# Kernel optimization log

Measured on AMD Instinct MI355X. Metric: run time of the kernel, lower is better.

Reference implementation:

```python
import jax, jax.numpy as jnp
from jax import lax
import numpy as np

D_MODEL = 1024
BATCH = 16
SEQ = 256
DEPTH = 4
DEC_BATCH = 8
DEC_SEQ = 2048
PAST_LEN = 256

GRID_W = 64
N_EVEN = (DEPTH + 1) // 2
N_ODD = DEPTH // 2
D_FF = 4 * D_MODEL
EPS = 1e-6
ROPE_BASE = 10000.0
CHUNK = 64
Q_BLOCK = 128
H_A = 4
DK_A = 64
DV_A = 128
GATE_RANK = 16
GATE_NORM = 16.0
H_B = 4
DK_B = 64
DV_B = 128
H_C = 8
Q_LORA = 256
KV_LORA = 256
QK_NOPE = 128
QK_ROPE = 64
V_HEAD_C = 128
A_QK = H_A * DK_A
A_V = H_A * DV_A
B_QK = H_B * DK_B
B_V = H_B * DV_B
EVEN_SPLITS = (A_QK, A_QK, A_V, A_V, 2 * GATE_RANK, B_QK, B_QK, B_V, B_V)
EVEN_IN = 2 * A_QK + 2 * A_V + 2 * GATE_RANK + 2 * B_QK + 2 * B_V
EVEN_OUT = A_V + B_V
ODD_SPLITS = (Q_LORA, KV_LORA, QK_ROPE)
ODD_IN = Q_LORA + KV_LORA + QK_ROPE


def rms_norm(x, g=None):
    xf = x.astype(jnp.float32)
    y = xf * lax.rsqrt(jnp.mean(jnp.square(xf), axis=-1, keepdims=True) + EPS)
    if g is not None:
        y = y * g.astype(jnp.float32)
    return y.astype(x.dtype)


def split_cols(x, sizes):
    return jnp.split(x, np.cumsum(sizes)[:-1].tolist(), axis=-1)


def ada_mod(cond, w_ada, b_ada):
    m = jnp.einsum('bd,de->be', jax.nn.silu(cond), w_ada) + b_ada
    return jnp.split(m[:, None, :], 6, axis=-1)


def pre_norm_mod(x, g, shift, scale):
    return rms_norm(x, g) * (1.0 + scale) + shift


def post_norm_residual(x, y, g, gate):
    return x + gate * rms_norm(y, g)


def sq_relu_mlp(h, w1, w2):
    u = jax.nn.relu(jnp.einsum('bld,df->blf', h, w1))
    return jnp.einsum('blf,fd->bld', jnp.square(u), w2)


def axial_rope(rows, rot_dim):
    row = jnp.repeat(jnp.arange(rows), GRID_W).astype(jnp.float32)
    col = jnp.tile(jnp.arange(GRID_W), rows).astype(jnp.float32)
    n_freq = rot_dim // 4
    inv = ROPE_BASE ** (-jnp.arange(n_freq, dtype=jnp.float32) / n_freq)
    ang = jnp.concatenate([row[:, None] * inv, col[:, None] * inv], axis=-1)
    return jnp.cos(ang), jnp.sin(ang)


def apply_rope(x, cos, sin):
    half = x.shape[-1] // 2
    xf = x.astype(jnp.float32)
    x1, x2 = xf[..., :half], xf[..., half:]
    c, s = cos[None, :, None, :], sin[None, :, None, :]
    return jnp.concatenate([x1 * c - x2 * s, x1 * s + x2 * c], axis=-1).astype(x.dtype)


def chunked_gated_scan(q, k, v, log_a, s0):
    nb, L, H, _ = q.shape
    dv = v.shape[-1]
    n = L // CHUNK

    def to_chunks(t):
        t = t.astype(jnp.float32).reshape(nb, n, CHUNK, H, t.shape[-1])
        return jnp.transpose(t, (1, 0, 3, 2, 4))

    qc, kc, vc, gc = to_chunks(q), to_chunks(k), to_chunks(v), to_chunks(log_a)
    causal_in_chunk = jnp.tril(jnp.ones((CHUNK, CHUNK), dtype=bool))

    def step(S, inp):
        qi, ki, vi, gi = inp
        b = jnp.cumsum(gi, axis=2)
        b_last = b[:, :, -1:, :]
        q_dec = qi * jnp.exp(b)
        k_inv = ki * jnp.exp(-b)
        a = jnp.where(causal_in_chunk, jnp.einsum('bhik,bhjk->bhij', q_dec, k_inv), 0.0)
        o = jnp.einsum('bhik,bhkv->bhiv', q_dec, S) + jnp.einsum('bhij,bhjv->bhiv', a, vi)
        k_up = ki * jnp.exp(b_last - b)
        S_new = jnp.exp(b_last[:, :, 0, :])[..., None] * S + jnp.einsum('bhjk,bhjv->bhkv', k_up, vi)
        return S_new, o

    S_fin, oc = lax.scan(step, s0.astype(jnp.float32), (qc, kc, vc, gc))
    o = jnp.transpose(oc, (1, 0, 3, 2, 4)).reshape(nb, L, H, dv)
    return o.astype(q.dtype), S_fin


def bidir_scan(q, k, v, log_a_fwd, log_a_bwd, s_fwd, s_bwd):
    flip = lambda t: jnp.flip(t, axis=1)
    o_f, S_f = chunked_gated_scan(q, k, v, log_a_fwd, s_fwd)
    o_b, S_b = chunked_gated_scan(flip(q), flip(k), flip(v), flip(log_a_bwd), s_bwd)
    return o_f + flip(o_b), S_f, S_b


def even_mixer(h, w_in, w_gk2, b_gk2, gla_norm, ret_decay, w_out, s_gla, s_ret, rope):
    nb, L, _ = h.shape
    proj = jnp.einsum('bld,de->ble', h, w_in)
    qa, ka, va, ga, gk_lr, qb, kb, vb, gb = split_cols(proj, EVEN_SPLITS)
    qa = qa.reshape(nb, L, H_A, DK_A) * DK_A ** -0.5
    ka = ka.reshape(nb, L, H_A, DK_A)
    va = va.reshape(nb, L, H_A, DV_A)
    gate_pre = jnp.einsum('bldr,drk->bldk', gk_lr.reshape(nb, L, 2, GATE_RANK), w_gk2) + b_gk2
    log_a = (jax.nn.log_sigmoid(gate_pre.astype(jnp.float32)) / GATE_NORM).reshape(nb, L, 2, H_A, DK_A)
    o_a, sa_f, sa_b = bidir_scan(qa, ka, va, log_a[:, :, 0], log_a[:, :, 1], s_gla[:, 0], s_gla[:, 1])
    o_a = rms_norm(o_a, gla_norm).reshape(nb, L, A_V) * jax.nn.silu(ga)
    qb = qb.reshape(nb, L, H_B, DK_B)
    kb = kb.reshape(nb, L, H_B, DK_B) * DK_B ** -0.5
    vb = vb.reshape(nb, L, H_B, DV_B)
    if rope is not None:
        qb, kb = apply_rope(qb, *rope), apply_rope(kb, *rope)
    log_g = -jnp.exp(ret_decay.astype(jnp.float32))
    g_f = jnp.broadcast_to(log_g[0][:, None], (nb, L, H_B, DK_B))
    g_b = jnp.broadcast_to(log_g[1][:, None], (nb, L, H_B, DK_B))
    o_b, sb_f, sb_b = bidir_scan(qb, kb, vb, g_f, g_b, s_ret[:, 0], s_ret[:, 1])
    o_b = rms_norm(o_b).reshape(nb, L, B_V) * jax.nn.silu(gb)
    y = jnp.einsum('ble,ed->bld', jnp.concatenate([o_a, o_b], axis=-1), w_out)
    return y, jnp.stack([sa_f, sa_b], axis=1), jnp.stack([sb_f, sb_b], axis=1)


def blocked_attention(q, k, v):
    nb, Lq, H, dq = q.shape
    dv = v.shape[-1]
    scale = dq ** -0.5
    kf, vf = k.astype(jnp.float32), v.astype(jnp.float32)
    qblocks = jnp.moveaxis(q.reshape(nb, Lq // Q_BLOCK, Q_BLOCK, H, dq), 1, 0)

    def one_block(qi):
        s = jnp.einsum('bqhd,bkhd->bhqk', qi.astype(jnp.float32), kf) * scale
        p = jax.nn.softmax(s, axis=-1)
        return jnp.einsum('bhqk,bkhv->bqhv', p, vf).astype(q.dtype)

    out = lax.map(one_block, qblocks)
    return jnp.moveaxis(out, 0, 1).reshape(nb, Lq, H, dv)


def mla_expand(ckv, kpe, w_kv_b, rope):
    nb, L, _ = ckv.shape
    kv = jnp.einsum('blr,re->ble', ckv, w_kv_b).reshape(nb, L, H_C, QK_NOPE + V_HEAD_C)
    k_pe = kpe[:, :, None, :]
    if rope is not None:
        k_pe = apply_rope(k_pe, *rope)
    k = jnp.concatenate([kv[..., :QK_NOPE], jnp.broadcast_to(k_pe, (nb, L, H_C, QK_ROPE))], axis=-1)
    return k, kv[..., QK_NOPE:]


def mla_mixer(h, w_in, q_a_norm, w_q_b, kv_a_norm, w_kv_b, w_out, rope, ckv_ctx=None, kpe_ctx=None):
    nb, L, _ = h.shape
    q_lat, ckv, kpe = split_cols(jnp.einsum('bld,de->ble', h, w_in), ODD_SPLITS)
    q = jnp.einsum('blr,re->ble', rms_norm(q_lat, q_a_norm), w_q_b).reshape(nb, L, H_C, QK_NOPE + QK_ROPE)
    ckv = rms_norm(ckv, kv_a_norm)
    k, v = mla_expand(ckv, kpe, w_kv_b, rope)
    if rope is not None:
        q = jnp.concatenate([q[..., :QK_NOPE], apply_rope(q[..., QK_NOPE:], *rope)], axis=-1)
    if ckv_ctx is not None:
        k_c, v_c = mla_expand(ckv_ctx, kpe_ctx, w_kv_b, None)
        k = jnp.concatenate([k_c, k], axis=1)
        v = jnp.concatenate([v_c, v], axis=1)
    o = blocked_attention(q, k, v)
    y = jnp.einsum('ble,ed->bld', o.reshape(nb, L, H_C * V_HEAD_C), w_out)
    return y, ckv, kpe


def setup_inputs(seed: int = 0) -> dict:
    key = jax.random.key(seed)
    ks = iter(jax.random.split(key, 32))
    nrm = lambda shape, scale: jax.random.normal(next(ks), shape, jnp.float32) * scale
    gain = lambda shape: 1.0 + nrm(shape, 0.05)
    decay_init = jnp.log(-jnp.log1p(-(2.0 ** (-5.0 - jnp.arange(H_B, dtype=jnp.float32)))))
    return {
        'x_prompt': nrm((BATCH, SEQ, D_MODEL), 1.0),
        'x_sample': nrm((DEC_BATCH, DEC_SEQ, D_MODEL), 1.0),
        'cache_ckv': nrm((DEC_BATCH, N_ODD, PAST_LEN, KV_LORA), 1.0),
        'cache_kpe': nrm((DEC_BATCH, N_ODD, PAST_LEN, QK_ROPE), 1.0),
        'state_gla': nrm((DEC_BATCH, N_EVEN, 2, H_A, DK_A, DV_A), 1.0),
        'state_ret': nrm((DEC_BATCH, N_EVEN, 2, H_B, DK_B, DV_B), 1.0),
        'c': nrm((DEC_BATCH, D_MODEL), 1.0),
        'c_ctx': nrm((D_MODEL,), 1.0),
        'w_ada': nrm((DEPTH, D_MODEL, 6 * D_MODEL), 0.5 * D_MODEL ** -0.5),
        'b_ada': nrm((DEPTH, 6 * D_MODEL), 0.02),
        'norm_mix_pre': gain((DEPTH, D_MODEL)),
        'norm_mix_post': gain((DEPTH, D_MODEL)),
        'norm_mlp_pre': gain((DEPTH, D_MODEL)),
        'norm_mlp_post': gain((DEPTH, D_MODEL)),
        'w_in_even': nrm((N_EVEN, D_MODEL, EVEN_IN), D_MODEL ** -0.5),
        'w_gk2': nrm((N_EVEN, 2, GATE_RANK, A_QK), GATE_RANK ** -0.5),
        'b_gk2': nrm((N_EVEN, 2, A_QK), 0.1),
        'gla_norm': gain((N_EVEN, DV_A)),
        'ret_decay': decay_init + nrm((N_EVEN, 2, H_B), 0.05),
        'w_out_even': nrm((N_EVEN, EVEN_OUT, D_MODEL), EVEN_OUT ** -0.5),
        'w_in_odd': nrm((N_ODD, D_MODEL, ODD_IN), D_MODEL ** -0.5),
        'q_a_norm': gain((N_ODD, Q_LORA)),
        'w_q_b': nrm((N_ODD, Q_LORA, H_C * (QK_NOPE + QK_ROPE)), Q_LORA ** -0.5),
        'kv_a_norm': gain((N_ODD, KV_LORA)),
        'w_kv_b': nrm((N_ODD, KV_LORA, H_C * (QK_NOPE + V_HEAD_C)), KV_LORA ** -0.5),
        'w_out_odd': nrm((N_ODD, H_C * V_HEAD_C, D_MODEL), (H_C * V_HEAD_C) ** -0.5),
        'w_mlp1': nrm((DEPTH, D_MODEL, D_FF), D_MODEL ** -0.5),
        'w_mlp2': nrm((DEPTH, D_FF, D_MODEL), D_FF ** -0.5),
    }


def reference(x_prompt, x_sample, cache_ckv, cache_kpe, state_gla, state_ret, c, c_ctx,
              w_ada, b_ada, norm_mix_pre, norm_mix_post, norm_mlp_pre, norm_mlp_post,
              w_in_even, w_gk2, b_gk2, gla_norm, ret_decay, w_out_even,
              w_in_odd, q_a_norm, w_q_b, kv_a_norm, w_kv_b, w_out_odd,
              w_mlp1, w_mlp2):
    n_lat = x_sample.shape[1]
    rows = n_lat // GRID_W
    rope_ret = axial_rope(rows, DK_B)
    rope_mla = axial_rope(rows, QK_ROPE)
    nb_ctx = x_prompt.shape[0]
    zero_gla = jnp.zeros((nb_ctx, 2, H_A, DK_A, DV_A), jnp.float32)
    zero_ret = jnp.zeros((nb_ctx, 2, H_B, DK_B, DV_B), jnp.float32)

    xc, xl = x_prompt, x_sample
    new_ckv, new_kpe, new_gla, new_ret = [], [], [], []
    for l in range(DEPTH):
        i = l // 2
        sh1c, sc1c, gt1c, sh2c, sc2c, gt2c = ada_mod(c_ctx[None, :], w_ada[l], b_ada[l])
        sh1l, sc1l, gt1l, sh2l, sc2l, gt2l = ada_mod(c, w_ada[l], b_ada[l])
        hc = pre_norm_mod(xc, norm_mix_pre[l], sh1c, sc1c)
        hl = pre_norm_mod(xl, norm_mix_pre[l], sh1l, sc1l)
# ... rest of the reference not shown
```

## Files before the change

kernel.hip:

```cpp
#include <hip/hip_runtime.h>
#include <hip/hip_bf16.h>
#include <cstdio>
#include <cstdint>
namespace pg8 {
#define PG8_LAS __attribute__((address_space(3)))
typedef unsigned short bf16_t;
typedef short bf16x8 __attribute__((ext_vector_type(8)));
typedef float f32x4 __attribute__((ext_vector_type(4)));
typedef unsigned u32x4 __attribute__((ext_vector_type(4)));
constexpr int BM = 256, BK = 64, HALF = 128, HTB = HALF * BK * 2  , STAGE_BYTES = 8 * HTB, NXCD = 8, WGM = 8;

__host__ __device__ __forceinline__ int lds_byte(int r, int c) { const int st = (r >> 4) * 2 + (c >> 5), rr = r & 15, cc = c & 31, ob = rr * 64 + cc * 2; return st * 1024 + (ob ^ (((ob >> 9) & 1) << 5)); }
__host__ __device__ __forceinline__ void stage_rc(int b, int& R, int& C) { const int st = b / 1024, sb = b % 1024, swz = sb ^ (((sb >> 9) & 1) << 5); R = (st >> 1) * 16 + swz / 64; C = (st & 1) * 32 + (swz % 64) / 2; }
__host__ __device__ __forceinline__ int perm32(int rho) { const int n = rho >> 4, i = rho & 15; return 8 * (i >> 2) + 4 * n + (i & 3); }

struct Unit { int pm, pn, ks, kt0, nt; };
struct Gemm { const bf16_t* A; const bf16_t* Bt; int M, N, K; };

struct StaticOrder {
    int nM, nN, nwg, G, c, ntk;
    __host__ __device__ void init(int M, int N, int G_, int c_, int K) { nM = M / BM; nN = N / BM; nwg = nM * nN; G = G_; c = c_; ntk = K / BK; }
    __host__ __device__ bool next(int i, Unit& u) const {
        const long L = (long)i * G + c; if (L >= nwg) return false;
        int wgid = (int)L; { const int q = nwg / NXCD, r = nwg % NXCD, xcd = wgid % NXCD, off = wgid / NXCD; wgid = (xcd < r ? xcd * (q + 1) : r * (q + 1) + (xcd - r) * q) + off; }
// ... 363 lines not shown
__device__ __forceinline__ const void* ldp(LAS unsigned char* lds, int i) {
    const volatile LAS unsigned* p = (const volatile LAS unsigned*)(lds + LDS_PT) + 2 * i;
    const unsigned lo = __builtin_amdgcn_readfirstlane(p[0]), hi = __builtin_amdgcn_readfirstlane(p[1]);
    return (const void*)(const GAS void*)(((unsigned long long)hi << 32) | lo);
}
#define PIN(i) ((const float*)ldp(F.lds, (i)))
#define POUT ((float*)ldp(F.lds, 28))
#define PWS ((unsigned char*)ldp(F.lds, 29))

__device__ __forceinline__ void p0_transpose_item(const float* W, int K, int N, bf16* WT, int kb, int n0, int dn0, LAS float* scr, int lane) {
    const int k0 = 64 * kb;
#pragma unroll 8
    for (int i = 0; i < 32; ++i) { const int kk = 2 * i + (lane >> 5); scr[kk * 33 + (lane & 31)] = W[(size_t)(k0 + kk) * N + n0 + (lane & 31)]; }
    LDS_WAIT(); asm volatile("" ::: "memory");
    const int c = lane & 7;
#pragma unroll
    for (int j = 0; j < 4; ++j) { const int n = (lane >> 3) + 8 * j; const LAS float* s = scr + (8 * c) * 33 + n;
        v4u o; o.x = pk2(s[0 * 33], s[1 * 33]); o.y = pk2(s[2 * 33], s[3 * 33]); o.z = pk2(s[4 * 33], s[5 * 33]); o.w = pk2(s[6 * 33], s[7 * 33]);
        *(GAS v4u*)(WT + (size_t)(dn0 + n) * K + k0 + 8 * c) = o; }
    LDS_WAIT(); asm volatile("" ::: "memory");
}
__device__ __forceinline__ int even_col_map(int n0) { return n0 < 1536 ? n0 : (n0 < 1568 ? 3072 + (n0 - 1536) : n0 - 32); }

__device__ __forceinline__ void p0_prologue(Frame& F, const Params& P) {
    unsigned char* ws = PWS;
    LAS float* scr = (LAS float*)(F.lds + F.wave * 16384);
    const int gw = F.vcu * NWAVES + F.wave, NGW = F.G * NWAVES;
    {
        LAS float* S = (LAS float*)(F.lds);
        LAS float* R = (LAS float*)(F.lds + 40960);
        { const float* cp_ = PIN(I_C); const float* cc_ = PIN(I_CCTX);
          for (int i = F.tid; i < 9 * 1024; i += 512) { const int n = i >> 10, d = i & 1023; const float cv = n < 8 ? cp_[n * 1024 + d] : cc_[d]; S[i] = siluf(cv); } }
        const float* wada_ = PIN(I_WADA); const float* bada_ = PIN(I_BADA);
        __syncthreads();
        for (int u = F.vcu; u < 256; u += F.G) {
            const int l = u >> 6, cb = (u & 63) * 96;
            if (F.tid < 384) {
                const int c4 = (F.tid % 24) * 4, part = F.tid / 24;
                const float* Wp = wada_ + ((size_t)l * 1024 + part * 64) * 6144 + cb + c4;
                f32x4 a[9];
#pragma unroll
                for (int n = 0; n < 9; ++n) a[n] = (f32x4){0.f, 0.f, 0.f, 0.f};
#pragma unroll 4
                for (int d = 0; d < 64; ++d) { const f32x4 w = *(const f32x4*)(Wp + (size_t)d * 6144);
#pragma unroll
                    for (int n = 0; n < 9; ++n) a[n] += w * S[n * 1024 + part * 64 + d]; }
#pragma unroll
                for (int n = 0; n < 9; ++n) *(LAS f32x4*)(R + (part * 9 + n) * 96 + c4) = a[n];
            }
            __syncthreads();
            for (int i = F.tid; i < 9 * 96; i += 512) { const int n = i / 96, c = i % 96; float s = 0.f;
#pragma unroll
                for (int p = 0; p < 16; ++p) s += R[(p * 9 + n) * 96 + c];
                ((float*)(ws + WS_MOD))[((size_t)l * 9 + n) * 6144 + cb + c] = s + bada_[l * 6144 + cb + c]; }
            __syncthreads();
        }
    }
    {
        int it = gw;
        const int I_E = (1024 / 64) * (EVEN_N / 32), I_OE = 16 * 32, I_O = 16 * (ODD_N / 32), I_QB = 4 * 48, I_KVB = 4 * 64, I_M1 = 16 * 128, I_M2 = 64 * 32;
        const int T_E = 2 * I_E, T_OE = 2 * I_OE, T_O = 2 * I_O, T_QB = 2 * I_QB, T_KVB = 2 * I_KVB, T_OO = 2 * I_OE, T_M1 = 4 * I_M1, T_M2 = 4 * I_M2;
        const int TOTAL = T_E + T_OE + T_O + T_QB + T_KVB + T_OO + T_M1 + T_M2;
        for (; it < TOTAL; it += NGW) {
            int r = it;
            if (r < T_E) { const int l = r / I_E, q = r % I_E, nb = EVEN_N / 32, kb = q / nb, n0 = (q % nb) * 32;
                p0_transpose_item(PIN(I_WINE) + (size_t)l * 1024 * EVEN_N, 1024, EVEN_N, (bf16*)(ws + WS_WINE) + (size_t)l * EVEN_NP * 1024, kb, n0, even_col_map(n0), scr, F.lane); continue; } r -= T_E;
            if (r < T_OE) { const int l = r / I_OE, q = r % I_OE, kb = q / 32, n0 = (q % 32) * 32;
                p0_transpose_item(PIN(I_WOUTE) + (size_t)l * 1024 * 1024, 1024, 1024, (bf16*)(ws + WS_WOUTE) + (size_t)l * 1024 * 1024, kb, n0, n0, scr, F.lane); continue; } r -= T_OE;
            if (r < T_O) { const int l = r / I_O, q = r % I_O, nb = ODD_N / 32, kb = q / nb, n0 = (q % nb) * 32;
                p0_transpose_item(PIN(I_WINO) + (size_t)l * 1024 * ODD_N, 1024, ODD_N, (bf16*)(ws + WS_WINO) + (size_t)l * ODD_NP * 1024, kb, n0, n0, scr, F.lane); continue; } r -= T_O;
            if (r < T_QB) { const int l = r / I_QB, q = r % I_QB, kb = q / 48, n0 = (q % 48) * 32;
                p0_transpose_item(PIN(I_WQB) + (size_t)l * 256 * 1536, 256, 1536, (bf16*)(ws + WS_WQB) + (size_t)l * 1536 * 256, kb, n0, n0, scr, F.lane); continue; } r -= T_QB;
            if (r < T_KVB) { const int l = r / I_KVB, q = r % I_KVB, kb = q / 64, n0 = (q % 64) * 32;
                p0_transpose_item(PIN(I_WKVB) + (size_t)l * 256 * 2048, 256, 2048, (bf16*)(ws + WS_WKVB) + (size_t)l * 2048 * 256, kb, n0, n0, scr, F.lane); continue; } r -= T_KVB;
            if (r < T_OO) { const int l = r / I_OE, q = r % I_OE, kb = q / 32, n0 = (q % 32) * 32;
                p0_transpose_item(PIN(I_WOUTO) + (size_t)l * 1024 * 1024, 1024, 1024, (bf16*)(ws + WS_WOUTO) + (size_t)l * 1024 * 1024, kb, n0, n0, scr, F.lane); continue; } r -= T_OO;
            if (r < T_M1) { const int l = r / I_M1, q = r % I_M1, kb = q / 128, n0 = (q % 128) * 32;
                p0_transpose_item(PIN(I_W1) + (size_t)l * 1024 * 4096, 1024, 4096, (bf16*)(ws + WS_W1) + (size_t)l * 4096 * 1024, kb, n0, n0, scr, F.lane); continue; } r -= T_M1;
            { const int l = r / I_M2, q = r % I_M2, kb = q / 32, n0 = (q % 32) * 32;
                p0_transpose_item(PIN(I_W2) + (size_t)l * 4096 * 1024, 4096, 1024, (bf16*)(ws + WS_W2) + (size_t)l * 1024 * 4096, kb, n0, n0, scr, F.lane); }
        }
    }
    const int gt = F.vcu * 512 + F.tid, NGT = F.G * 512;
    for (int i = gt; i < 2 * 224 * 128; i += NGT) { const int l = i / (224 * 128), q = i % (224 * 128); *(GAS v4u*)((bf16*)(ws + WS_WINE) + ((size_t)l * EVEN_NP + EVEN_N) * 1024 + (size_t)q * 8) = (v4u){0u, 0u, 0u, 0u}; }
    for (int i = gt; i < 2 * 192 * 128; i += NGT) { const int l = i / (192 * 128), q = i % (192 * 128); *(GAS v4u*)((bf16*)(ws + WS_WINO) + ((size_t)l * ODD_NP + ODD_N) * 1024 + (size_t)q * 8) = (v4u){0u, 0u, 0u, 0u}; }
    for (int i = gt; i < 2048 * 32; i += NGT) { const int t = i >> 5, j = i & 31; const float inv = powf(10000.0f, -(float)(j & 15) / 16.0f);
        const float ang = (float)(j < 16 ? (t >> 6) : (t & 63)) * inv;
        ((float*)(ws + WS_ROPE))[i] = cosf(ang); ((float*)(ws + WS_ROPE))[65536 + i] = sinf(ang); }
}

__device__ __forceinline__ void row_y(f32x4 (&yv)[4], const bf16* Y, const bf16* SL, int row, int l4) {
    if (row < 16384) {
#pragma unroll
        for (int j = 0; j < 4; ++j) { const v2u yw = *(const v2u*)(Y + (size_t)row * D + l4 + 256 * j); yv[j] = (f32x4){bflo(yw.x), bfhi(yw.x), bflo(yw.y), bfhi(yw.y)}; }
    } else {
        const bf16* sp = SL + (size_t)(row - 16384) * D + l4;
#pragma unroll
        for (int j = 0; j < 4; ++j) { const v2u w0 = *(const v2u*)(sp + 256 * j), w1 = *(const v2u*)(sp + 4194304 + 256 * j), w2 = *(const v2u*)(sp + 2 * 4194304 + 256 * j), w3 = *(const v2u*)(sp + 3 * 4194304 + 256 * j);
            yv[j] = ((f32x4){bflo(w0.x), bfhi(w0.x), bflo(w0.y), bfhi(w0.y)} + (f32x4){bflo(w1.x), bfhi(w1.x), bflo(w1.y), bfhi(w1.y)}) +
                    ((f32x4){bflo(w2.x), bfhi(w2.x), bflo(w2.y), bfhi(w2.y)} + (f32x4){bflo(w3.x), bfhi(w3.x), bflo(w3.y), bfhi(w3.y)}); }
    }
}
__device__ __forceinline__ void row_post(f32x4 (&v)[4], const f32x4 (&yv)[4], const float* g_post, const float* gate, int n, int l4) {
    float s = 0.f;
#pragma unroll
    for (int j = 0; j < 4; ++j) s += (yv[j][0] * yv[j][0] + yv[j][1] * yv[j][1]) + (yv[j][2] * yv[j][2] + yv[j][3] * yv[j][3]);
    const float rstd = __builtin_amdgcn_rsqf(wave_sum(s) * (1.0f / 1024.0f) + EPS);
#pragma unroll
// ... 47 lines not shown
        if (row < M) {
            const int n = row < M_CTX ? 8 : ((row - M_CTX) >> 11);
            f32x4 v[4], yv[4];
#pragma unroll
            for (int j = 0; j < 4; ++j) v[j] = (f32x4){bflo(xw[i][j].x), bfhi(xw[i][j].x), bflo(xw[i][j].y), bfhi(xw[i][j].y)};
            row_y(yv, Y, SL, row, l4); row_post(v, yv, g_post, gate, n, l4);
#pragma unroll
            for (int j = 0; j < 4; ++j) *(f32x4*)(OUT + (size_t)row * D + l4 + 256 * j) = v[j];
        } }
}

__device__ __forceinline__ int crow(int r, int hi) { return (r & 3) + 8 * (r >> 2) + 4 * hi; }
__device__ __forceinline__ unsigned cvtpk(float lo, float hi) { return pk2(lo, hi); }
#define SBAR() __builtin_amdgcn_sched_barrier(0)
__device__ __forceinline__ int vst_row(int k, int NB) { const int kk = (k & ~0xC) | ((k & 4) << 1) | ((k & 8) >> 1); return (kk >> 3) * NB * 512 + (kk & 7) * 64; }
__device__ __forceinline__ int vst(int k, int c, int NB) { return vst_row(k, NB) + (c >> 5) * 512 + (c & 31) * 2; }
__device__ __forceinline__ int v_rd_base(int lane) { return ((lane & 3) << 3) | (((lane >> 2) & 3) << 6) | (((lane >> 4) & 1) << 5) | (((lane >> 5) & 1) << 8); }
template <int OFF> __device__ __forceinline__ s16x4 tr_read(unsigned vb) { s16x4 r; asm volatile("ds_read_b64_tr_b16 %0, %1 offset:%2" : "=&v"(r) : "v"(vb), "i"(OFF) : "memory"); return r; }
#define PKF(L, H) ((bf16x8){L[0], L[1], L[2], L[3], H[0], H[1], H[2], H[3]})
#define PK4(P, BASE, OUT) do { unsigned a0_ = cvtpk(P[BASE + 0], P[BASE + 1]), a1_ = cvtpk(P[BASE + 2], P[BASE + 3]);   \
    unsigned b0_ = cvtpk(P[BASE + 4], P[BASE + 5]), b1_ = cvtpk(P[BASE + 6], P[BASE + 7]);                              \
    auto r0_ = __builtin_amdgcn_permlane32_swap(a0_, b0_, false, false); auto r1_ = __builtin_amdgcn_permlane32_swap(a1_, b1_, false, false); \
    v4u w_ = {r0_[0], r1_[0], r0_[1], r1_[1]}; OUT = __builtin_bit_cast(bf16x8, w_); } while (0)
__device__ __forceinline__ float logsig(float x) { return fminf(x, 0.f) - __logf(1.0f + __expf(-fabsf(x))); }

constexpr int SC_QD = 0, SC_KI = 8192, SC_VT = 16384, SC_ST = 32768, SC_BT = 49152, SC_GK = 65536, SC_TOT = 69632, SC_DL = 71680, SC_W2 = 71936;
__device__ __forceinline__ void scan_phase(Frame& F, const Params& P, int li) {
    unsigned char* ws = PWS;
    const bf16* PROJ = (const bf16*)(ws + WS_BIG);
    const float* ROPE = (const float*)(ws + WS_ROPE);
    LAS unsigned char* G = F.lds;
    const unsigned gaddr = (unsigned)(uintptr_t)G;
    const int ri = F.wave >> 2, dq = F.wave & 3;
    for (int u0 = F.bid; u0 < 256; u0 += F.G) for (int kk_ = 0; kk_ < (u0 < 128 ? 1 : 2); ++kk_) {
        __syncthreads();
        const bool lat = u0 < 128; const int u = lat ? u0 : 2 * (u0 - 128) + kk_;
        const int sb = u >> 4, hh = (u >> 1) & 7, dir = u & 1;
        const int L = lat ? L_LAT : L_CTX, row0 = lat ? M_CTX + sb * L_LAT : sb * L_CTX, NC = L / 64;
        const bool gla = hh < 4; const int h = hh & 3;
        const int qc = (gla ? PC_QA : PC_QB) + h * 64, kc = (gla ? PC_KA : PC_KB) + h * 64, vc = (gla ? PC_VA : PC_VB) + h * 128, gkc = PC_GK + dir * 16;
        bf16* OUT = (bf16*)(ws + (dir == 0 ? WS_Y : WS_HB));
        const float* rdec_p = PIN(I_RDEC); const float* wgk2_p = PIN(I_WGK2); const float* bgk2_p = PIN(I_BGK2);
        const float lgr = gla ? 0.f : -__expf(rdec_p[(li * 2 + dir) * 4 + h]);
        f32x16 sacc;
        { int t0_ = F.tid; asm volatile("" : "+v"(t0_)); const int lane = t0_ & 63, r32 = lane & 31, hi = lane >> 5;
          if (gla) { LAS float* W2 = (LAS float*)(G + SC_W2);
              for (int i = t0_; i < 16 * 64; i += 512) W2[i] = wgk2_p[((size_t)(li * 2 + dir) * 16 + (i >> 6)) * 256 + h * 64 + (i & 63)];
              if (t0_ < 64) W2[1024 + t0_] = bgk2_p[(li * 2 + dir) * 256 + h * 64 + t0_]; }
          else if (t0_ < 64) ((LAS float*)(G + SC_DL))[t0_] = __expf(64.0f * lgr);
          const float* S0 = (gla ? PIN(I_SGLA) : PIN(I_SRET)) + ((size_t)((sb * 2 + li) * 2 + dir) * 4 + h) * 8192;
          if (lat) {
#pragma unroll
              for (int r = 0; r < 16; ++r) sacc[r] = S0[(32 * ri + crow(r, hi)) * 128 + 32 * dq + r32];
          } else sacc = f32x16{};
#pragma unroll
          for (int r = 0; r < 16; r += 2) { const unsigned w = pk2(sacc[r], sacc[r + 1]);
              LAS unsigned char* sp_ = G + SC_ST + (hi + 4 * ri) * 2048 + dq * 512 + r32 * 2 + ((r >> 3) & 1) * 4096 + ((r & 3) + 4 * ((r >> 2) & 1)) * 64;
              *(LAS unsigned short*)sp_ = (unsigned short)w; *(LAS unsigned short*)(sp_ + 64) = (unsigned short)(w >> 16); } }
        v2u pq0, pq1, pk0, pk1; v4u pv0, pv1; unsigned pgk = 0;
#define SC_TOK(s, i) (dir == 0 ? 64 * (s) + (i) : L - 1 - (64 * (s) + (i)))
#define SC_LOAD(s) do { const unsigned ro_ = (unsigned)(row0 + SC_TOK(s, sti)) * (unsigned)(EVEN_NP * 2); const char* pc_ = (const char*)PROJ; \
        pq0 = *(const v2u*)(pc_ + (ro_ + (unsigned)(qc + 4 * c4) * 2u)); pq1 = *(const v2u*)(pc_ + (ro_ + (unsigned)(qc + 32 + 4 * c4) * 2u)); \
        pk0 = *(const v2u*)(pc_ + (ro_ + (unsigned)(kc + 4 * c4) * 2u)); pk1 = *(const v2u*)(pc_ + (ro_ + (unsigned)(kc + 32 + 4 * c4) * 2u)); \
        pv0 = *(const v4u*)(pc_ + (ro_ + (unsigned)(vc + 16 * c4) * 2u)); pv1 = *(const v4u*)(pc_ + (ro_ + (unsigned)(vc + 16 * c4 + 8) * 2u)); \
        if (gla) pgk = *(const unsigned*)(pc_ + (ro_ + (unsigned)(gkc + 2 * c4) * 2u)); } while (0)
        { int t0_ = F.tid; asm volatile("" : "+v"(t0_)); const int sti = t0_ >> 3, c4 = t0_ & 7; SC_LOAD(0); }
        for (int s = 0; s < NC; ++s) {
            int tid_o = F.tid; asm volatile("" : "+v"(tid_o));
            const int lane = tid_o & 63, r32 = lane & 31, hi = lane >> 5, sti = tid_o >> 3, c4 = tid_o & 7;
            const int tok = SC_TOK(s, sti);
            if (gla) {
                { LAS float* GK = (LAS float*)(G + SC_GK) + sti * 16 + 2 * c4; GK[0] = bflo(pgk); GK[1] = bfhi(pgk); }
                LDS_WAIT(); __syncthreads();
                const int k = tid_o & 63, tq = tid_o >> 6; float cs[8]; float run = 0.f;
                float w2[16]; const LAS float* W2 = (const LAS float*)(G + SC_W2);
#pragma unroll
                for (int r = 0; r < 16; ++r) w2[r] = W2[r * 64 + k];
                const float bias2 = W2[1024 + k];
#pragma unroll
                for (int j = 0; j < 8; ++j) { const LAS f32x4* gp = (const LAS f32x4*)((LAS float*)(G + SC_GK) + (8 * tq + j) * 16);
                    const f32x4 g0 = gp[0], g1 = gp[1], g2 = gp[2], g3 = gp[3];
                    float a = bias2;
                    a += g0[0] * w2[0] + g0[1] * w2[1] + g0[2] * w2[2] + g0[3] * w2[3];
                    a += g1[0] * w2[4] + g1[1] * w2[5] + g1[2] * w2[6] + g1[3] * w2[7];
                    a += g2[0] * w2[8] + g2[1] * w2[9] + g2[2] * w2[10] + g2[3] * w2[11];
                    a += g3[0] * w2[12] + g3[1] * w2[13] + g3[2] * w2[14] + g3[3] * w2[15];
                    run += logsig(a) * (1.0f / 16.0f); cs[j] = run; }
                ((LAS float*)(G + SC_TOT))[tq * 64 + k] = run;
                LDS_WAIT(); __syncthreads();
                float pre = 0.f;
#pragma unroll
                for (int q = 0; q < 7; ++q) { const float tv = ((LAS float*)(G + SC_TOT))[q * 64 + k]; pre += (q < tq) ? tv : 0.f; }
#pragma unroll
                for (int j = 0; j < 8; ++j) ((LAS float*)(G + SC_BT))[(8 * tq + j) * 64 + k] = pre + cs[j];
                if (tq == 7) ((LAS float*)(G + SC_DL))[k] = __expf(pre + cs[7]);
                LDS_WAIT(); __syncthreads();
            } else { __syncthreads(); }
            {
                float q[8], kk[8];
                q[0] = bflo(pq0.x); q[1] = bfhi(pq0.x); q[2] = bflo(pq0.y); q[3] = bfhi(pq0.y); q[4] = bflo(pq1.x); q[5] = bfhi(pq1.x); q[6] = bflo(pq1.y); q[7] = bfhi(pq1.y);
                kk[0] = bflo(pk0.x); kk[1] = bfhi(pk0.x); kk[2] = bflo(pk0.y); kk[3] = bfhi(pk0.y); kk[4] = bflo(pk1.x); kk[5] = bfhi(pk1.x); kk[6] = bflo(pk1.y); kk[7] = bfhi(pk1.y);
                if (gla) {
                    const f32x4 x0 = *(const LAS f32x4*)((LAS float*)(G + SC_BT) + sti * 64 + 4 * c4), x1 = *(const LAS f32x4*)((LAS float*)(G + SC_BT) + sti * 64 + 32 + 4 * c4);
#pragma unroll
                    for (int e = 0; e < 4; ++e) { const float e0 = __expf(x0[e]), e1 = __expf(x1[e]);
                        q[e] *= 0.125f * e0; kk[e] *= __builtin_amdgcn_rcpf(e0); q[4 + e] *= 0.125f * e1; kk[4 + e] *= __builtin_amdgcn_rcpf(e1); }
                } else {
                    if (lat) {
                        const float* cp = ROPE + (size_t)tok * 32 + 4 * c4; const f32x4 cv = *(const f32x4*)cp, sv = *(const f32x4*)(cp + 65536);
#pragma unroll
                        for (int e = 0; e < 4; ++e) { const float c = cv[e], sn = sv[e];
                            const float q1 = q[e], q2 = q[4 + e]; q[e] = q1 * c - q2 * sn; q[4 + e] = q1 * sn + q2 * c;
                            const float k1 = kk[e], k2 = kk[4 + e]; kk[e] = k1 * c - k2 * sn; kk[4 + e] = k1 * sn + k2 * c; }
                    }
                    const float bb = (float)(sti + 1) * lgr, eb = __expf(bb), ek = 0.125f * __builtin_amdgcn_rcpf(eb);
#pragma unroll
                    for (int e = 0; e < 8; ++e) { q[e] *= eb; kk[e] *= ek; }
                }
                *(LAS v2u*)(G + SC_QD + vst(sti, 4 * c4, 2)) = (v2u){pk2(q[0], q[1]), pk2(q[2], q[3])};
                *(LAS v2u*)(G + SC_QD + vst(sti, 32 + 4 * c4, 2)) = (v2u){pk2(q[4], q[5]), pk2(q[6], q[7])};
                *(LAS v2u*)(G + SC_KI + vst(sti, 4 * c4, 2)) = (v2u){pk2(kk[0], kk[1]), pk2(kk[2], kk[3])};
                *(LAS v2u*)(G + SC_KI + vst(sti, 32 + 4 * c4, 2)) = (v2u){pk2(kk[4], kk[5]), pk2(kk[6], kk[7])};
                *(LAS v4u*)(G + SC_VT + vst(sti, 16 * c4, 4)) = pv0; *(LAS v4u*)(G + SC_VT + vst(sti, 16 * c4 + 8, 4)) = pv1;
            }
            LDS_WAIT(); __syncthreads();
            if (s + 1 < NC) SC_LOAD(s + 1);
            bf16x8 qf[4]; bf16x8 pa0, pa1, pa2, pa3;
            { const int qb_ = vst_row(32 * ri + r32, 2) + 16 * hi;
              qf[0] = *(const LAS bf16x8*)(G + SC_QD + qb_); qf[1] = *(const LAS bf16x8*)(G + SC_QD + qb_ + 32); qf[2] = *(const LAS bf16x8*)(G + SC_QD + qb_ + 512); qf[3] = *(const LAS bf16x8*)(G + SC_QD + qb_ + 544); }
            { f32x16 p0 = {}, p1 = {};
              const int kb0 = vst_row(r32, 2) + 16 * hi, kb1 = vst_row(32 + r32, 2) + 16 * hi;
              { const bf16x8 a0 = *(const LAS bf16x8*)(G + SC_KI + kb0), a1 = *(const LAS bf16x8*)(G + SC_KI + kb0 + 32), a2 = *(const LAS bf16x8*)(G + SC_KI + kb0 + 512), a3 = *(const LAS bf16x8*)(G + SC_KI + kb0 + 544);
                p0 = __builtin_amdgcn_mfma_f32_32x32x16_bf16(a0, qf[0], p0, 0, 0, 0); p0 = __builtin_amdgcn_mfma_f32_32x32x16_bf16(a1, qf[1], p0, 0, 0, 0);
                p0 = __builtin_amdgcn_mfma_f32_32x32x16_bf16(a2, qf[2], p0, 0, 0, 0); p0 = __builtin_amdgcn_mfma_f32_32x32x16_bf16(a3, qf[3], p0, 0, 0, 0); }
              if (ri == 1) {
                  const bf16x8 c0 = *(const LAS bf16x8*)(G + SC_KI + kb1), c1 = *(const LAS bf16x8*)(G + SC_KI + kb1 + 32), c2 = *(const LAS bf16x8*)(G + SC_KI + kb1 + 512), c3 = *(const LAS bf16x8*)(G + SC_KI + kb1 + 544);
                  p1 = __builtin_amdgcn_mfma_f32_32x32x16_bf16(c0, qf[0], p1, 0, 0, 0); p1 = __builtin_amdgcn_mfma_f32_32x32x16_bf16(c1, qf[1], p1, 0, 0, 0);
                  p1 = __builtin_amdgcn_mfma_f32_32x32x16_bf16(c2, qf[2], p1, 0, 0, 0); p1 = __builtin_amdgcn_mfma_f32_32x32x16_bf16(c3, qf[3], p1, 0, 0, 0); }
// ... 18 lines not shown
                  *(bf16*)(dst_ + a_) = (bf16)w_; *(bf16*)(dst_ + (dir == 0 ? a_ + (unsigned)(D * 2) : a_ - (unsigned)(D * 2))) = (bf16)(w_ >> 16); } }
            __syncthreads();
            { const unsigned kt = gaddr + SC_KI + v_rd_base(lane) + ri * 512;
              bf16x8 kf[4];
              { const s16x4 l0_ = tr_read<0>(kt), h0_ = tr_read<1024>(kt), l1_ = tr_read<2048>(kt), h1_ = tr_read<2048 + 1024>(kt), l2_ = tr_read<4096>(kt), h2_ = tr_read<4096 + 1024>(kt), l3_ = tr_read<6144>(kt), h3_ = tr_read<6144 + 1024>(kt);
                asm volatile("s_waitcnt lgkmcnt(0)" ::: "memory"); SBAR();
                kf[0] = PKF(l0_, h0_); kf[1] = PKF(l1_, h1_); kf[2] = PKF(l2_, h2_); kf[3] = PKF(l3_, h3_); }
#pragma unroll
              for (int ks = 0; ks < 4; ++ks) sacc = __builtin_amdgcn_mfma_f32_32x32x16_bf16(kf[ks], vf_[ks], sacc, 0, 0, 0);
              const int stb_ = (hi + 4 * ri) * 2048 + dq * 512 + r32 * 2;
#pragma unroll
              for (int r = 0; r < 16; r += 2) { const int dk = 32 * ri + crow(r, hi); const float dl0 = ((LAS float*)(G + SC_DL))[dk], dl1 = ((LAS float*)(G + SC_DL))[dk + 1];
                  sacc[r] *= dl0; sacc[r + 1] *= dl1; const unsigned w_ = pk2(sacc[r], sacc[r + 1]);
                  LAS unsigned char* sp_ = G + SC_ST + stb_ + ((r >> 3) & 1) * 4096 + ((r & 3) + 4 * ((r >> 2) & 1)) * 64;
                  *(LAS unsigned short*)sp_ = (unsigned short)w_; *(LAS unsigned short*)(sp_ + 64) = (unsigned short)(w_ >> 16); } }
        }
        if (!lat) { int l2 = F.lane; asm volatile("" : "+v"(l2)); const int r32 = l2 & 31, hi = l2 >> 5; float* SO = POUT + (gla ? OUT_SGLA : OUT_SRET) + ((size_t)((sb * 2 + li) * 2 + dir) * 4 + h) * 8192;
#pragma unroll
            for (int r = 0; r < 16; ++r) SO[(32 * ri + crow(r, hi)) * 128 + 32 * dq + r32] = sacc[r]; }
    }
#undef SC_TOK
#undef SC_LOAD
#undef SC_FR4
}
__device__ __forceinline__ void scan_combine(Frame& F, const Params& P, int li) {
    unsigned char* ws = PWS;
    const char* PROJ = (const char*)(ws + WS_BIG); const char* OF = (const char*)(ws + WS_Y); char* OB = (char*)(ws + WS_HB);
    const int gw = F.vcu * NWAVES + F.wave, NGW = F.G * NWAVES, lane = F.lane, hh = lane >> 3, dv = (lane & 7) * 16;
    f32x4 gn[4];
    { const float* gp_ = PIN(I_GLAN) + li * 128 + dv;
#pragma unroll
      for (int j = 0; j < 4; ++j) gn[j] = hh < 4 ? *(const f32x4*)(gp_ + 4 * j) : (f32x4){1.f, 1.f, 1.f, 1.f}; }
    const unsigned gcol = (unsigned)((hh < 4 ? PC_GA : PC_GB) + (hh & 3) * 128 + dv) * 2u, ocol = (unsigned)(hh * 128 + dv) * 2u;
    for (int row = gw; row < M; row += 2 * NGW) {
        v4u a[2][2], b[2][2], g[2][2];
#pragma unroll
        for (int i = 0; i < 2; ++i) { const int r_ = row + i * NGW; if (r_ < M) {
            const unsigned off = (unsigned)r_ * (unsigned)(D * 2) + ocol, goff = (unsigned)r_ * (unsigned)(EVEN_NP * 2) + gcol;
            a[i][0] = *(const v4u*)(OF + off); a[i][1] = *(const v4u*)(OF + off + 16); b[i][0] = *(const v4u*)(OB + off); b[i][1] = *(const v4u*)(OB + off + 16);
            g[i][0] = *(const v4u*)(PROJ + goff); g[i][1] = *(const v4u*)(PROJ + goff + 16); } }
#pragma unroll
        for (int i = 0; i < 2; ++i) { const int r_ = row + i * NGW; if (r_ < M) {
            const unsigned off = (unsigned)r_ * (unsigned)(D * 2) + ocol;
            float x[16], gg[16];
#pragma unroll
            for (int hf = 0; hf < 2; ++hf)
// ... 328 lines not shown
```

Baseline: 3.394 ms.

## Defer odd-layer weight prep into scan phases and MFMA-ize GLA gate projection

Splits the one-time weight transpose and adaLN modulation prologue into a mask-driven setup_work routine. Only layers 0 and 2 (even) are prepared up front; the odd-layer weights are prepared at the end of each scan phase, on idle workgroups when the grid has 256 blocks, so this prep overlaps with the scan instead of stalling the start. Separately, the GLA low-rank gate projection now runs as a single MFMA per wave with per-lane prefix sums instead of scalar LDS-based dot products. It also swaps __expf/__logf for direct exp2/log intrinsics. Risks: the ordering of these writes must still precede the odd layers that read them, and the gate path now leans on bf16 precision and a hard-coded wave assignment.

```diff
diff --git a/kernel.hip b/kernel.hip
--- a/kernel.hip
+++ b/kernel.hip
@@ -409,10 +409,10 @@
 }
 __device__ __forceinline__ int even_col_map(int n0) { return n0 < 1536 ? n0 : (n0 < 1568 ? 3072 + (n0 - 1536) : n0 - 32); }
 
-__device__ __forceinline__ void p0_prologue(Frame& F, const Params& P) {
+__device__ __forceinline__ void setup_work(Frame& F, const Params& P, int wgi, int nwg, int lmask, int emask, int omask) {
     unsigned char* ws = PWS;
     LAS float* scr = (LAS float*)(F.lds + F.wave * 16384);
-    const int gw = F.vcu * NWAVES + F.wave, NGW = F.G * NWAVES;
+    __syncthreads();
     {
         LAS float* S = (LAS float*)(F.lds);
         LAS float* R = (LAS float*)(F.lds + 40960);
@@ -420,8 +420,10 @@
           for (int i = F.tid; i < 9 * 1024; i += 512) { const int n = i >> 10, d = i & 1023; const float cv = n < 8 ? cp_[n * 1024 + d] : cc_[d]; S[i] = siluf(cv); } }
         const float* wada_ = PIN(I_WADA); const float* bada_ = PIN(I_BADA);
         __syncthreads();
-        for (int u = F.vcu; u < 256; u += F.G) {
-            const int l = u >> 6, cb = (u & 63) * 96;
+        const int nl = __builtin_popcount(lmask);
+        for (int uu = wgi; uu < nl * 64; uu += nwg) {
+            int li_ = uu >> 6, l = 0; { int m_ = lmask; for (int k_ = 0; k_ < 4; ++k_) { if (m_ & 1) { if (li_ == 0) { l = k_; break; } --li_; } m_ >>= 1; } }
+            const int cb = (uu & 63) * 96;
             if (F.tid < 384) {
                 const int c4 = (F.tid % 24) * 4, part = F.tid / 24;
                 const float* Wp = wada_ + ((size_t)l * 1024 + part * 64) * 6144 + cb + c4;
@@ -444,33 +446,44 @@
         }
     }
     {
-        int it = gw;
+        const int wk = wgi * NWAVES + F.wave, NW = nwg * NWAVES; int base = 0;
+#define SEG(sel, count, ...) do { if (sel) { for (int q = (wk + NW - base % NW) % NW; q < (count); q += NW) { __VA_ARGS__; } base += (count); } } while (0)
         const int I_E = (1024 / 64) * (EVEN_N / 32), I_OE = 16 * 32, I_O = 16 * (ODD_N / 32), I_QB = 4 * 48, I_KVB = 4 * 64, I_M1 = 16 * 128, I_M2 = 64 * 32;
-        const int T_E = 2 * I_E, T_OE = 2 * I_OE, T_O = 2 * I_O, T_QB = 2 * I_QB, T_KVB = 2 * I_KVB, T_OO = 2 * I_OE, T_M1 = 4 * I_M1, T_M2 = 4 * I_M2;
-        const int TOTAL = T_E + T_OE + T_O + T_QB + T_KVB + T_OO + T_M1 + T_M2;
-        for (; it < TOTAL; it += NGW) {
-            int r = it;
-            if (r < T_E) { const int l = r / I_E, q = r % I_E, nb = EVEN_N / 32, kb = q / nb, n0 = (q % nb) * 32;
-                p0_transpose_item(PIN(I_WINE) + (size_t)l * 1024 * EVEN_N, 1024, EVEN_N, (bf16*)(ws + WS_WINE) + (size_t)l * EVEN_NP * 1024, kb, n0, even_col_map(n0), scr, F.lane); continue; } r -= T_E;
-            if (r < T_OE) { const int l = r / I_OE, q = r % I_OE, kb = q / 32, n0 = (q % 32) * 32;
-                p0_transpose_item(PIN(I_WOUTE) + (size_t)l * 1024 * 1024, 1024, 1024, (bf16*)(ws + WS_WOUTE) + (size_t)l * 1024 * 1024, kb, n0, n0, scr, F.lane); continue; } r -= T_OE;
-            if (r < T_O) { const int l = r / I_O, q = r % I_O, nb = ODD_N / 32, kb = q / nb, n0 = (q % nb) * 32;
-                p0_transpose_item(PIN(I_WINO) + (size_t)l * 1024 * ODD_N, 1024, ODD_N, (bf16*)(ws + WS_WINO) + (size_t)l * ODD_NP * 1024, kb, n0, n0, scr, F.lane); continue; } r -= T_O;
-            if (r < T_QB) { const int l = r / I_QB, q = r % I_QB, kb = q / 48, n0 = (q % 48) * 32;
-                p0_transpose_item(PIN(I_WQB) + (size_t)l * 256 * 1536, 256, 1536, (bf16*)(ws + WS_WQB) + (size_t)l * 1536 * 256, kb, n0, n0, scr, F.lane); continue; } r -= T_QB;
-            if (r < T_KVB) { const int l = r / I_KVB, q = r % I_KVB, kb = q / 64, n0 = (q % 64) * 32;
-                p0_transpose_item(PIN(I_WKVB) + (size_t)l * 256 * 2048, 256, 2048, (bf16*)(ws + WS_WKVB) + (size_t)l * 2048 * 256, kb, n0, n0, scr, F.lane); continue; } r -= T_KVB;
-            if (r < T_OO) { const int l = r / I_OE, q = r % I_OE, kb = q / 32, n0 = (q % 32) * 32;
-                p0_transpose_item(PIN(I_WOUTO) + (size_t)l * 1024 * 1024, 1024, 1024, (bf16*)(ws + WS_WOUTO) + (size_t)l * 1024 * 1024, kb, n0, n0, scr, F.lane); continue; } r -= T_OO;
-            if (r < T_M1) { const int l = r / I_M1, q = r % I_M1, kb = q / 128, n0 = (q % 128) * 32;
-                p0_transpose_item(PIN(I_W1) + (size_t)l * 1024 * 4096, 1024, 4096, (bf16*)(ws + WS_W1) + (size_t)l * 4096 * 1024, kb, n0, n0, scr, F.lane); continue; } r -= T_M1;
-            { const int l = r / I_M2, q = r % I_M2, kb = q / 32, n0 = (q % 32) * 32;
-                p0_transpose_item(PIN(I_W2) + (size_t)l * 4096 * 1024, 4096, 1024, (bf16*)(ws + WS_W2) + (size_t)l * 1024 * 4096, kb, n0, n0, scr, F.lane); }
-        }
-    }
+#pragma unroll
+        for (int l = 0; l < 2; ++l) {
+            SEG((emask >> l) & 1, I_E, { const int nb = EVEN_N / 32, kb = q / nb, n0 = (q % nb) * 32;
+                p0_transpose_item(PIN(I_WINE) + (size_t)l * 1024 * EVEN_N, 1024, EVEN_N, (bf16*)(ws + WS_WINE) + (size_t)l * EVEN_NP * 1024, kb, n0, even_col_map(n0), scr, F.lane); });
+            SEG((emask >> l) & 1, I_OE, { const int kb = q / 32, n0 = (q % 32) * 32;
+                p0_transpose_item(PIN(I_WOUTE) + (size_t)l * 1024 * 1024, 1024, 1024, (bf16*)(ws + WS_WOUTE) + (size_t)l * 1024 * 1024, kb, n0, n0, scr, F.lane); });
+            SEG((omask >> l) & 1, I_O, { const int nb = ODD_N / 32, kb = q / nb, n0 = (q % nb) * 32;
+                p0_transpose_item(PIN(I_WINO) + (size_t)l * 1024 * ODD_N, 1024, ODD_N, (bf16*)(ws + WS_WINO) + (size_t)l * ODD_NP * 1024, kb, n0, n0, scr, F.lane); });
+            SEG((omask >> l) & 1, I_QB, { const int kb = q / 48, n0 = (q % 48) * 32;
+                p0_transpose_item(PIN(I_WQB) + (size_t)l * 256 * 1536, 256, 1536, (bf16*)(ws + WS_WQB) + (size_t)l * 1536 * 256, kb, n0, n0, scr, F.lane); });
+            SEG((omask >> l) & 1, I_KVB, { const int kb = q / 64, n0 = (q % 64) * 32;
+                p0_transpose_item(PIN(I_WKVB) + (size_t)l * 256 * 2048, 256, 2048, (bf16*)(ws + WS_WKVB) + (size_t)l * 2048 * 256, kb, n0, n0, scr, F.lane); });
+            SEG((omask >> l) & 1, I_OE, { const int kb = q / 32, n0 = (q % 32) * 32;
+                p0_transpose_item(PIN(I_WOUTO) + (size_t)l * 1024 * 1024, 1024, 1024, (bf16*)(ws + WS_WOUTO) + (size_t)l * 1024 * 1024, kb, n0, n0, scr, F.lane); });
+        }
+#pragma unroll
+        for (int l = 0; l < 4; ++l) {
+            SEG((lmask >> l) & 1, I_M1, { const int kb = q / 128, n0 = (q % 128) * 32;
+                p0_transpose_item(PIN(I_W1) + (size_t)l * 1024 * 4096, 1024, 4096, (bf16*)(ws + WS_W1) + (size_t)l * 4096 * 1024, kb, n0, n0, scr, F.lane); });
+            SEG((lmask >> l) & 1, I_M2, { const int kb = q / 32, n0 = (q % 32) * 32;
+                p0_transpose_item(PIN(I_W2) + (size_t)l * 4096 * 1024, 4096, 1024, (bf16*)(ws + WS_W2) + (size_t)l * 1024 * 4096, kb, n0, n0, scr, F.lane); });
+        }
+#undef SEG
+    }
+    const int gt = wgi * 512 + F.tid, NGT = nwg * 512;
+#pragma unroll
+    for (int l = 0; l < 2; ++l) {
+        if ((emask >> l) & 1) for (int i = gt; i < 224 * 128; i += NGT) *(GAS v4u*)((bf16*)(ws + WS_WINE) + ((size_t)l * EVEN_NP + EVEN_N) * 1024 + (size_t)i * 8) = (v4u){0u, 0u, 0u, 0u};
+        if ((omask >> l) & 1) for (int i = gt; i < 192 * 128; i += NGT) *(GAS v4u*)((bf16*)(ws + WS_WINO) + ((size_t)l * ODD_NP + ODD_N) * 1024 + (size_t)i * 8) = (v4u){0u, 0u, 0u, 0u};
+    }
+}
+__device__ __forceinline__ void p0_prologue(Frame& F, const Params& P) {
+    unsigned char* ws = PWS;
+    setup_work(F, P, F.vcu, F.G, 0x5, 0x3, 0x0);
     const int gt = F.vcu * 512 + F.tid, NGT = F.G * 512;
-    for (int i = gt; i < 2 * 224 * 128; i += NGT) { const int l = i / (224 * 128), q = i % (224 * 128); *(GAS v4u*)((bf16*)(ws + WS_WINE) + ((size_t)l * EVEN_NP + EVEN_N) * 1024 + (size_t)q * 8) = (v4u){0u, 0u, 0u, 0u}; }
-    for (int i = gt; i < 2 * 192 * 128; i += NGT) { const int l = i / (192 * 128), q = i % (192 * 128); *(GAS v4u*)((bf16*)(ws + WS_WINO) + ((size_t)l * ODD_NP + ODD_N) * 1024 + (size_t)q * 8) = (v4u){0u, 0u, 0u, 0u}; }
     for (int i = gt; i < 2048 * 32; i += NGT) { const int t = i >> 5, j = i & 31; const float inv = powf(10000.0f, -(float)(j & 15) / 16.0f);
         const float ang = (float)(j < 16 ? (t >> 6) : (t & 63)) * inv;
         ((float*)(ws + WS_ROPE))[i] = cosf(ang); ((float*)(ws + WS_ROPE))[65536 + i] = sinf(ang); }
@@ -564,7 +577,8 @@
     unsigned b0_ = cvtpk(P[BASE + 4], P[BASE + 5]), b1_ = cvtpk(P[BASE + 6], P[BASE + 7]);                              \
     auto r0_ = __builtin_amdgcn_permlane32_swap(a0_, b0_, false, false); auto r1_ = __builtin_amdgcn_permlane32_swap(a1_, b1_, false, false); \
     v4u w_ = {r0_[0], r1_[0], r0_[1], r1_[1]}; OUT = __builtin_bit_cast(bf16x8, w_); } while (0)
-__device__ __forceinline__ float logsig(float x) { return fminf(x, 0.f) - __logf(1.0f + __expf(-fabsf(x))); }
+__device__ __forceinline__ float fexp(float x) { return __builtin_amdgcn_exp2f(x * 1.4426950408889634f); }
+__device__ __forceinline__ float logsig(float x) { return fminf(x, 0.f) - 0.6931471805599453f * __builtin_amdgcn_logf(1.0f + __builtin_amdgcn_exp2f(-1.4426950408889634f * fabsf(x))); }
 
 constexpr int SC_QD = 0, SC_KI = 8192, SC_VT = 16384, SC_ST = 32768, SC_BT = 49152, SC_GK = 65536, SC_TOT = 69632, SC_DL = 71680, SC_W2 = 71936;
 __device__ __forceinline__ void scan_phase(Frame& F, const Params& P, int li) {
@@ -583,13 +597,13 @@
         const int qc = (gla ? PC_QA : PC_QB) + h * 64, kc = (gla ? PC_KA : PC_KB) + h * 64, vc = (gla ? PC_VA : PC_VB) + h * 128, gkc = PC_GK + dir * 16;
         bf16* OUT = (bf16*)(ws + (dir == 0 ? WS_Y : WS_HB));
         const float* rdec_p = PIN(I_RDEC); const float* wgk2_p = PIN(I_WGK2); const float* bgk2_p = PIN(I_BGK2);
-        const float lgr = gla ? 0.f : -__expf(rdec_p[(li * 2 + dir) * 4 + h]);
-        f32x16 sacc;
+        const float lgr = gla ? 0.f : -fexp(rdec_p[(li * 2 + dir) * 4 + h]);
+        f32x16 sacc; v4u w2f = {0u, 0u, 0u, 0u}; float gbias = 0.f;
         { int t0_ = F.tid; asm volatile("" : "+v"(t0_)); const int lane = t0_ & 63, r32 = lane & 31, hi = lane >> 5;
-          if (gla) { LAS float* W2 = (LAS float*)(G + SC_W2);
-              for (int i = t0_; i < 16 * 64; i += 512) W2[i] = wgk2_p[((size_t)(li * 2 + dir) * 16 + (i >> 6)) * 256 + h * 64 + (i & 63)];
-              if (t0_ < 64) W2[1024 + t0_] = bgk2_p[(li * 2 + dir) * 256 + h * 64 + t0_]; }
-          else if (t0_ < 64) ((LAS float*)(G + SC_DL))[t0_] = __expf(64.0f * lgr);
+          if (gla && F.wave < 4) { const int kcol = h * 64 + 32 * (F.wave & 1) + r32; const float* wp_ = wgk2_p + ((size_t)(li * 2 + dir) * 16 + 8 * hi) * 256 + kcol;
+              w2f = (v4u){pk2(wp_[0], wp_[256]), pk2(wp_[512], wp_[768]), pk2(wp_[1024], wp_[1280]), pk2(wp_[1536], wp_[1792])};
+              gbias = bgk2_p[(li * 2 + dir) * 256 + kcol]; }
+          if (!gla && t0_ < 64) ((LAS float*)(G + SC_DL))[t0_] = fexp(64.0f * lgr);
           const float* S0 = (gla ? PIN(I_SGLA) : PIN(I_SRET)) + ((size_t)((sb * 2 + li) * 2 + dir) * 4 + h) * 8192;
           if (lat) {
 #pragma unroll
@@ -599,43 +613,50 @@
           for (int r = 0; r < 16; r += 2) { const unsigned w = pk2(sacc[r], sacc[r + 1]);
               LAS unsigned char* sp_ = G + SC_ST + (hi + 4 * ri) * 2048 + dq * 512 + r32 * 2 + ((r >> 3) & 1) * 4096 + ((r & 3) + 4 * ((r >> 2) & 1)) * 64;
               *(LAS unsigned short*)sp_ = (unsigned short)w; *(LAS unsigned short*)(sp_ + 64) = (unsigned short)(w >> 16); } }
-        v2u pq0, pq1, pk0, pk1; v4u pv0, pv1; unsigned pgk = 0;
+        v2u pq0, pq1, pk0, pk1; v4u pv0, pv1; v4u pga = {0u, 0u, 0u, 0u};
 #define SC_TOK(s, i) (dir == 0 ? 64 * (s) + (i) : L - 1 - (64 * (s) + (i)))
 #define SC_LOAD(s) do { const unsigned ro_ = (unsigned)(row0 + SC_TOK(s, sti)) * (unsigned)(EVEN_NP * 2); const char* pc_ = (const char*)PROJ; \
         pq0 = *(const v2u*)(pc_ + (ro_ + (unsigned)(qc + 4 * c4) * 2u)); pq1 = *(const v2u*)(pc_ + (ro_ + (unsigned)(qc + 32 + 4 * c4) * 2u)); \
         pk0 = *(const v2u*)(pc_ + (ro_ + (unsigned)(kc + 4 * c4) * 2u)); pk1 = *(const v2u*)(pc_ + (ro_ + (unsigned)(kc + 32 + 4 * c4) * 2u)); \
         pv0 = *(const v4u*)(pc_ + (ro_ + (unsigned)(vc + 16 * c4) * 2u)); pv1 = *(const v4u*)(pc_ + (ro_ + (unsigned)(vc + 16 * c4 + 8) * 2u)); \
-        if (gla) pgk = *(const unsigned*)(pc_ + (ro_ + (unsigned)(gkc + 2 * c4) * 2u)); } while (0)
-        { int t0_ = F.tid; asm volatile("" : "+v"(t0_)); const int sti = t0_ >> 3, c4 = t0_ & 7; SC_LOAD(0); }
+        if (gla && F.wave < 4) pga = *(const v4u*)(pc_ + ((unsigned)(row0 + SC_TOK(s, 32 * (F.wave >> 1) + (lane & 31))) * (unsigned)(EVEN_NP * 2) + (unsigned)(gkc + 8 * (lane >> 5)) * 2u)); } while (0)
+        { int t0_ = F.tid; asm volatile("" : "+v"(t0_)); const int sti = t0_ >> 3, c4 = t0_ & 7, lane = t0_ & 63; SC_LOAD(0); }
         for (int s = 0; s < NC; ++s) {
             int tid_o = F.tid; asm volatile("" : "+v"(tid_o));
             const int lane = tid_o & 63, r32 = lane & 31, hi = lane >> 5, sti = tid_o >> 3, c4 = tid_o & 7;
             const int tok = SC_TOK(s, sti);
             if (gla) {
-                { LAS float* GK = (LAS float*)(G + SC_GK) + sti * 16 + 2 * c4; GK[0] = bflo(pgk); GK[1] = bfhi(pgk); }
+                __syncthreads();
+                float cs[16]; float tsum = 0.f; const int th = F.wave >> 1, kq = 32 * (F.wave & 1) + r32;
+                if (F.wave < 4) {
+                    f32x16 gp;
+#pragma unroll
+                    for (int r = 0; r < 16; ++r) gp[r] = gbias;
+                    gp = __builtin_amdgcn_mfma_f32_32x32x16_bf16(__builtin_bit_cast(bf16x8, pga), __builtin_bit_cast(bf16x8, w2f), gp, 0, 0, 0);
+                    float g4[4], o4[4];
+#pragma unroll
+                    for (int j = 0; j < 4; ++j) { float run = 0.f;
+#pragma unroll
+                        for (int e = 0; e < 4; ++e) { run += logsig(gp[4 * j + e]) * (1.0f / 16.0f); cs[4 * j + e] = run; }
+                        g4[j] = run; }
+#pragma unroll
+                    for (int j = 0; j < 4; ++j) o4[j] = __shfl_xor(g4[j], 32);
+                    float acc_ = 0.f;
+#pragma unroll
+                    for (int j = 0; j < 4; ++j) { const float off = acc_ + (hi ? o4[j] : 0.f);
+#pragma unroll
+                        for (int e = 0; e < 4; ++e) cs[4 * j + e] += off;
+                        acc_ += g4[j] + o4[j]; }
+                    tsum = acc_;
+                    if (hi == 0) ((LAS float*)(G + SC_TOT))[th * 64 + kq] = tsum;
+                }
                 LDS_WAIT(); __syncthreads();
-                const int k = tid_o & 63, tq = tid_o >> 6; float cs[8]; float run = 0.f;
-                float w2[16]; const LAS float* W2 = (const LAS float*)(G + SC_W2);
-#pragma unroll
-                for (int r = 0; r < 16; ++r) w2[r] = W2[r * 64 + k];
-                const float bias2 = W2[1024 + k];
-#pragma unroll
-                for (int j = 0; j < 8; ++j) { const LAS f32x4* gp = (const LAS f32x4*)((LAS float*)(G + SC_GK) + (8 * tq + j) * 16);
-                    const f32x4 g0 = gp[0], g1 = gp[1], g2 = gp[2], g3 = gp[3];
-                    float a = bias2;
-                    a += g0[0] * w2[0] + g0[1] * w2[1] + g0[2] * w2[2] + g0[3] * w2[3];
-                    a += g1[0] * w2[4] + g1[1] * w2[5] + g1[2] * w2[6] + g1[3] * w2[7];
-                    a += g2[0] * w2[8] + g2[1] * w2[9] + g2[2] * w2[10] + g2[3] * w2[11];
-                    a += g3[0] * w2[12] + g3[1] * w2[13] + g3[2] * w2[14] + g3[3] * w2[15];
-                    run += logsig(a) * (1.0f / 16.0f); cs[j] = run; }
-                ((LAS float*)(G + SC_TOT))[tq * 64 + k] = run;
-                LDS_WAIT(); __syncthreads();
-                float pre = 0.f;
-#pragma unroll
-                for (int q = 0; q < 7; ++q) { const float tv = ((LAS float*)(G + SC_TOT))[q * 64 + k]; pre += (q < tq) ? tv : 0.f; }
-#pragma unroll
-                for (int j = 0; j < 8; ++j) ((LAS float*)(G + SC_BT))[(8 * tq + j) * 64 + k] = pre + cs[j];
-                if (tq == 7) ((LAS float*)(G + SC_DL))[k] = __expf(pre + cs[7]);
+                if (F.wave < 4) {
+                    const float t0v = ((LAS float*)(G + SC_TOT))[kq]; const float pre = th ? t0v : 0.f;
+#pragma unroll
+                    for (int r = 0; r < 16; ++r) ((LAS float*)(G + SC_BT))[(32 * th + crow(r, hi)) * 64 + kq] = pre + cs[r];
+                    if (th == 1 && hi == 0) ((LAS float*)(G + SC_DL))[kq] = fexp(pre + tsum);
+                }
                 LDS_WAIT(); __syncthreads();
             } else { __syncthreads(); }
             {
@@ -645,7 +666,7 @@
                 if (gla) {
                     const f32x4 x0 = *(const LAS f32x4*)((LAS float*)(G + SC_BT) + sti * 64 + 4 * c4), x1 = *(const LAS f32x4*)((LAS float*)(G + SC_BT) + sti * 64 + 32 + 4 * c4);
 #pragma unroll
-                    for (int e = 0; e < 4; ++e) { const float e0 = __expf(x0[e]), e1 = __expf(x1[e]);
+                    for (int e = 0; e < 4; ++e) { const float e0 = fexp(x0[e]), e1 = fexp(x1[e]);
                         q[e] *= 0.125f * e0; kk[e] *= __builtin_amdgcn_rcpf(e0); q[4 + e] *= 0.125f * e1; kk[4 + e] *= __builtin_amdgcn_rcpf(e1); }
                 } else {
                     if (lat) {
@@ -655,7 +676,7 @@
                             const float q1 = q[e], q2 = q[4 + e]; q[e] = q1 * c - q2 * sn; q[4 + e] = q1 * sn + q2 * c;
                             const float k1 = kk[e], k2 = kk[4 + e]; kk[e] = k1 * c - k2 * sn; kk[4 + e] = k1 * sn + k2 * c; }
                     }
-                    const float bb = (float)(sti + 1) * lgr, eb = __expf(bb), ek = 0.125f * __builtin_amdgcn_rcpf(eb);
+                    const float bb = (float)(sti + 1) * lgr, eb = fexp(bb), ek = 0.125f * __builtin_amdgcn_rcpf(eb);
 #pragma unroll
                     for (int e = 0; e < 8; ++e) { q[e] *= eb; kk[e] *= ek; }
                 }
@@ -720,6 +741,8 @@
 #undef SC_TOK
 #undef SC_LOAD
 #undef SC_FR4
+    if (F.G == 256 && F.bid >= 128) { if (li == 0) setup_work(F, P, F.bid - 128, 128, 0x2, 0x0, 0x1); else setup_work(F, P, F.bid - 128, 128, 0x8, 0x0, 0x2); }
+    else if (F.G != 256) { if (li == 0) setup_work(F, P, F.bid, F.G, 0x2, 0x0, 0x1); else setup_work(F, P, F.bid, F.G, 0x8, 0x0, 0x2); }
 }
 __device__ __forceinline__ void scan_combine(Frame& F, const Params& P, int li) {
     unsigned char* ws = PWS;
```

Result: no change. 3.346 ms (-1.4%).
